# Kernel optimization log

Hardware: AMD Instinct MI355X
Metric: run time of the kernel (lower is better)

The kernel has to match this reference:

```python
import math
import jax, jax.numpy as jnp
from jax import lax

D_MODEL = 2048
BATCH = 4
SEQ = 2048
DEPTH = 2
DEC_BATCH = 128
DEC_SEQ = 4

N_EVEN = (DEPTH + 1) // 2
N_ODD = DEPTH // 2
PLE_DIM = 256
D_FF = 4 * D_MODEL
CONV_W = 4
CHUNK = 64
LN_EPS = 1e-5
RMS_EPS = 1e-6
DN_ALPHA = (2 * DEPTH) ** 0.25
DN_BETA = (8 * DEPTH) ** -0.25

A_HEADS = D_MODEL // 256
A_DK = 128
A_DV = 128
A_QK = A_HEADS * A_DK
A_V = A_HEADS * A_DV
LRU_W = D_MODEL // 2
B_BLOCKS = 8
B_BW = LRU_W // B_BLOCKS
LRU_C = 8.0
CONV_CH = 2 * A_QK + A_V + LRU_W
PROJ_E = CONV_CH + A_V + LRU_W + 2 * A_HEADS
MIX_E = A_V + LRU_W
C_HEADS = D_MODEL // 256
C_DK = 128
C_DV = 256
C_QK = C_HEADS * C_DK
C_V = C_HEADS * C_DV
PROJ_O = 2 * C_QK + 2 * C_V + 2 * C_HEADS


F32 = jnp.float32


def layer_norm(x, g, b):
    xf = x.astype(F32)
    mu = jnp.mean(xf, -1, keepdims=True)
    var = jnp.mean(jnp.square(xf - mu), -1, keepdims=True)
    return ((xf - mu) * lax.rsqrt(var + LN_EPS) * g.astype(F32) + b.astype(F32)).astype(x.dtype)


def rms_norm(x, w):
    xf = x.astype(F32)
    return xf * lax.rsqrt(jnp.mean(xf * xf, -1, keepdims=True) + RMS_EPS) * w.astype(F32)


def l2_normalize(x):
    xf = x.astype(F32)
    return xf * lax.rsqrt(jnp.sum(xf * xf, -1, keepdims=True) + 1e-6)


def causal_conv(u, buf, w, b):
    T = u.shape[1]
    full = jnp.concatenate([buf.astype(u.dtype), u], axis=1)
    out = sum(full[:, j:j + T] * w[j] for j in range(CONV_W)) + b
    return out, full[:, T:]


def to_chunks(x, L):
    B, T, H = x.shape[:3]
    x = x.reshape((B, T // L, L, H) + x.shape[3:])
    return jnp.moveaxis(x, (1, 3), (0, 2))


def from_chunks(x):
    x = jnp.moveaxis(x, (0, 2), (1, 3))
    B, NC, L, H = x.shape[:4]
    return x.reshape((B, NC * L, H) + x.shape[4:])


def gated_delta_rule(q, k, v, g, beta, s0, L):
    qc, kc, vc = (to_chunks(t.astype(F32), L) for t in (q, k, v))
    gc = jnp.cumsum(to_chunks(g.astype(F32), L), axis=-1)
    bc = to_chunks(beta.astype(F32), L)
    idx = jnp.arange(L)
    tril = idx[:, None] >= idx[None, :]
    decay = jnp.exp(jnp.where(tril, gc[..., :, None] - gc[..., None, :], -jnp.inf))
    kb = kc * bc[..., None]
    m_strict = jnp.where(idx[:, None] > idx[None, :],
                         jnp.einsum('nbhid,nbhjd->nbhij', kb, kc) * decay, 0.0)
    eye = jnp.eye(L, dtype=F32)
    t_inv = lax.linalg.triangular_solve(eye + m_strict, jnp.broadcast_to(eye, m_strict.shape),
                                        left_side=True, lower=True)
    u = jnp.einsum('nbhij,nbhjd->nbhid', t_inv, vc * bc[..., None])
    w = jnp.einsum('nbhij,nbhjd->nbhid', t_inv, kb * jnp.exp(gc)[..., None])
    qk = jnp.einsum('nbhid,nbhjd->nbhij', qc, kc) * decay

    def step(s, xs):
        q_i, k_i, u_i, w_i, qk_i, g_i = xs
        v_new = u_i - jnp.einsum('bhik,bhkv->bhiv', w_i, s)
        o = (jnp.einsum('bhik,bhkv->bhiv', q_i * jnp.exp(g_i)[..., None], s)
             + jnp.einsum('bhij,bhjv->bhiv', qk_i, v_new))
        g_last = g_i[..., -1:]
        s = (s * jnp.exp(g_last)[..., None]
             + jnp.einsum('bhik,bhiv->bhkv', k_i * jnp.exp(g_last - g_i)[..., None], v_new))
        return s, o

    s_fin, o = lax.scan(step, s0.astype(F32), (qc, kc, u, w, qk, gc))
    return from_chunks(o), s_fin


def rg_lru(x, r_pre, i_pre, lam, h0):
    log_a = -LRU_C * jax.nn.sigmoid(r_pre.astype(F32)) * jax.nn.softplus(-lam.astype(F32))
    a = jnp.exp(log_a)
    bx = jnp.sqrt(-jnp.expm1(2.0 * log_a)) * jax.nn.sigmoid(i_pre.astype(F32)) * x.astype(F32)
    bx = bx.at[:, 0].add(a[:, 0] * h0.astype(F32))

    def combine(left, right):
        a1, b1 = left
        a2, b2 = right
        return a1 * a2, a2 * b1 + b2

    _, h = lax.associative_scan(combine, (a, bx), axis=1)
    return h, h[:, -1]


def mlstm_chunked(q, k, v, ig, fg, c0, n0, m0, L):
    qc, kc, vc = (to_chunks(t.astype(F32), L) for t in (q, k, v))
    igc = to_chunks(ig.astype(F32), L)
    bcum = jnp.cumsum(jax.nn.log_sigmoid(to_chunks(fg.astype(F32), L)), axis=-1)
    idx = jnp.arange(L)
    tril = idx[:, None] >= idx[None, :]
    d_intra = jnp.where(tril, bcum[..., :, None] - bcum[..., None, :] + igc[..., None, :], -jnp.inf)
    g_end = bcum[..., -1:] - bcum + igc
    qk = jnp.einsum('nbhtk,nbhsk->nbhts', qc, kc)

    def step(carry, xs):
        c, n, m = carry
        q_i, k_i, v_i, b_i, d_i, ge_i, qk_i = xs
        inter = b_i + m[..., None]
        m_t = jnp.maximum(inter, jnp.max(d_i, -1))
        e = jnp.exp(inter - m_t)
        s = qk_i * jnp.exp(d_i - m_t[..., None])
        num = (e[..., None] * jnp.einsum('bhtk,bhvk->bhtv', q_i, c)
               + jnp.einsum('bhts,bhsv->bhtv', s, v_i))
        den = e * jnp.einsum('bhtk,bhk->bht', q_i, n) + jnp.sum(s, -1)
        h = num / jnp.maximum(jnp.abs(den), jnp.exp(-m_t))[..., None]
        b_last = b_i[..., -1]
        m_new = jnp.maximum(b_last + m, jnp.max(ge_i, -1))
        sc = jnp.exp(b_last + m - m_new)
        w_s = jnp.exp(ge_i - m_new[..., None])
        c = sc[..., None, None] * c + jnp.einsum('bhs,bhsv,bhsk->bhvk', w_s, v_i, k_i)
        n = sc[..., None] * n + jnp.einsum('bhs,bhsk->bhk', w_s, k_i)
        return (c, n, m_new), h

    (c, n, m), h = lax.scan(step, (c0.astype(F32), n0.astype(F32), m0.astype(F32)),
                            (qc, kc, vc, bcum, d_intra, g_end, qk))
    return from_chunks(h), c, n, m


def delta_lru_mixer(x, conv_buf, s_delta, h_lru, w_in, w_conv, b_conv, a_log, dt_bias, norm_w,
                    w_r, b_r, w_i, b_i, lam, w_out, L):
    B, T, _ = x.shape
    proj = x @ w_in
    s1 = CONV_CH
    s2 = s1 + A_V
    s3 = s2 + LRU_W
    s4 = s3 + A_HEADS
    conv_in, z, gate, a_pre, b_pre = jnp.split(proj, [s1, s2, s3, s4], axis=-1)
    conv_out, conv_new = causal_conv(conv_in, conv_buf, w_conv, b_conv)
    q, k, v, xr = jnp.split(conv_out, [A_QK, 2 * A_QK, 2 * A_QK + A_V], axis=-1)
    q = l2_normalize(jax.nn.silu(q).reshape(B, T, A_HEADS, A_DK)) * (A_DK ** -0.5)
    k = l2_normalize(jax.nn.silu(k).reshape(B, T, A_HEADS, A_DK))
    v = jax.nn.silu(v).reshape(B, T, A_HEADS, A_DV)
    g = -jnp.exp(a_log.astype(F32)) * jax.nn.softplus(a_pre.astype(F32) + dt_bias.astype(F32))
    beta = jax.nn.sigmoid(b_pre.astype(F32))
    o, s_new = gated_delta_rule(q, k, v, g, beta, s_delta, L)
    y_a = (rms_norm(o, norm_w) * jax.nn.silu(z.reshape(B, T, A_HEADS, A_DV).astype(F32))).reshape(B, T, A_V)
    xb = xr.reshape(B, T, B_BLOCKS, B_BW)
    r_pre = jnp.einsum('btnc,ncd->btnd', xb, w_r).reshape(B, T, LRU_W) + b_r
    i_pre = jnp.einsum('btnc,ncd->btnd', xb, w_i).reshape(B, T, LRU_W) + b_i
    h, h_last = rg_lru(xr, r_pre, i_pre, lam, h_lru)
    y_b = h * jax.nn.gelu(gate.astype(F32))
    y = jnp.concatenate([y_a, y_b], axis=-1).astype(x.dtype) @ w_out
    return y, conv_new, s_new, h_last


def mlstm_mixer(x, c0, n0, m0, w_in, b_ig, b_fg, norm_w, w_out, L):
    B, T, _ = x.shape
    proj = x @ w_in
    cuts = [C_QK, 2 * C_QK, 2 * C_QK + C_V, 2 * C_QK + 2 * C_V, 2 * C_QK + 2 * C_V + C_HEADS]
    q, k, v, o_pre, ig, fg = jnp.split(proj, cuts, axis=-1)
    q = q.reshape(B, T, C_HEADS, C_DK)
    k = k.reshape(B, T, C_HEADS, C_DK) * (C_DK ** -0.5)
    v = v.reshape(B, T, C_HEADS, C_DV)
    ig = ig.astype(F32) + b_ig.astype(F32)
    fg = fg.astype(F32) + b_fg.astype(F32)
    h, c, n, m = mlstm_chunked(q, k, v, ig, fg, c0, n0, m0, L)
    y = rms_norm(h, norm_w.reshape(C_HEADS, C_DV)) * jax.nn.sigmoid(o_pre.reshape(B, T, C_HEADS, C_DV).astype(F32))
    y = y.reshape(B, T, C_V).astype(x.dtype) @ w_out
    return y, c, n, m


def run_trunk(x, p, conv, delta, lru, mc, mn, mm, W):
    T = x.shape[1]
    L = math.gcd(T, CHUNK)
    conv_o, delta_o, lru_o, mc_o, mn_o, mm_o = [], [], [], [], [], []
    for layer in range(DEPTH):
        j = layer // 2
        if layer % 2 == 0:
            mix, cb, sd, hl = delta_lru_mixer(
                x, conv[j], delta[j], lru[j], W['w_in_e'][j], W['w_conv_e'][j], W['b_conv_e'][j],
                W['a_log_e'][j], W['dt_bias_e'][j], W['delta_norm_e'][j], W['lru_wr_e'][j],
                W['lru_br_e'][j], W['lru_wi_e'][j], W['lru_bi_e'][j], W['lru_lambda_e'][j],
                W['w_out_e'][j], L)
            conv_o.append(cb)
            delta_o.append(sd)
            lru_o.append(hl)
        else:
            mix, c, n, m = mlstm_mixer(
                x, mc[j], mn[j], mm[j], W['w_in_o'][j], W['b_ig_o'][j], W['b_fg_o'][j],
                W['mlstm_norm_o'][j], W['w_out_o'][j], L)
            mc_o.append(c)
            mn_o.append(n)
            mm_o.append(m)
        h = layer_norm(DN_ALPHA * x + mix.astype(x.dtype), W['ln1_g'][layer], W['ln1_b'][layer])
        ff = jnp.square(jax.nn.relu(h @ W['w_up'][layer])) @ W['w_down'][layer]
        h = layer_norm(DN_ALPHA * h + ff, W['ln2_g'][layer], W['ln2_b'][layer])
        gate = jax.nn.sigmoid((h @ W['w_ple_gate'][layer]).astype(F32))
        x = (h.astype(F32) + gate * (p[layer] @ W['w_ple'][layer]).astype(F32)).astype(x.dtype)
    return (x, jnp.stack(conv_o), jnp.stack(delta_o), jnp.stack(lru_o),
            jnp.stack(mc_o), jnp.stack(mn_o), jnp.stack(mm_o))


def setup_inputs(seed: int = 0) -> dict:
    key = jax.random.key(seed)
    ks = iter(jax.random.split(key, 48))

# ... rest of the reference not shown
```

## Files before the change

kernel.hip:

```cpp
#include <hip/hip_runtime.h>
#include <hip/hip_cooperative_groups.h>
#include <cstdio>
#include <cstdint>
namespace cg = cooperative_groups;

#ifndef PROBE_MASK
#define PROBE_MASK 0
#endif
#define PROBE_P (-1)
#define PROBE_SUB 0
#ifndef MK_N_LAUNCHES
#define MK_N_LAUNCHES 1
#endif

namespace pg8 {
#define PG8_LAS __attribute__((address_space(3)))
typedef unsigned short bf16_t;
typedef short bf16x8 __attribute__((ext_vector_type(8)));
typedef float f32x4 __attribute__((ext_vector_type(4)));
typedef unsigned u32x4 __attribute__((ext_vector_type(4)));
constexpr int BM = 256, BK = 64, HALF = 128, HTB = HALF * BK * 2, STAGE_BYTES = 8 * HTB, NXCD = 8, WGM = 8;

__host__ __device__ __forceinline__ int lds_byte(int r, int c) { const int st = (r >> 4) * 2 + (c >> 5), rr = r & 15, cc = c & 31, ob = rr * 64 + cc * 2; return st * 1024 + (ob ^ (((ob >> 9) & 1) << 5)); }
__host__ __device__ __forceinline__ void stage_rc(int b, int& R, int& C) { const int st = b / 1024, sb = b % 1024, swz = sb ^ (((sb >> 9) & 1) << 5); R = (st >> 1) * 16 + swz / 64; C = (st & 1) * 32 + (swz % 64) / 2; }
// ... 46 lines not shown
__device__ __forceinline__ void store_chunk(const f32x4 (&acc)[2][2][4][2], const Unit& u, float* C1, int ldc, int wr, int wc, int fr, int fq) {
    const int row0 = u.pm * BM + wr * 64 + fr, col0 = u.pn * BM + wc * 32 + 8 * fq; float* Cb = C1 + ((long)(u.dst - 1) * 512 - 8192) * (long)ldc;
#pragma unroll
    for (int ai = 0; ai < 2; ++ai)
#pragma unroll
        for (int m = 0; m < 4; ++m) { float* rowp = Cb + (size_t)(row0 + ai * HALF + m * 16) * ldc + col0;
#pragma unroll
            for (int bj = 0; bj < 2; ++bj) { *(f32x4*)(rowp + bj * HALF) = acc[ai][bj][m][0]; *(f32x4*)(rowp + bj * HALF + 4) = acc[ai][bj][m][1]; } }
}
struct EpiLnStat {
    static constexpr bool PERM = true, AFTER_DRAIN = false;
    bf16_t* VB; float* ST; const bf16_t* resid; float* C1; int ldc; int mrows; float alpha;
    __device__ __forceinline__ void operator()(const f32x4 (&acc)[2][2][4][2], const Unit& u, int wr, int wc, int fr, int fq) const {
        if (u.dst) { store_chunk(acc, u, C1, ldc, wr, wc, fr, fq); return; }
        const int row0 = u.pm * BM + wr * 64 + fr, col0 = u.pn * BM + wc * 32 + 8 * fq;
#pragma unroll
        for (int ai = 0; ai < 2; ++ai)
#pragma unroll
            for (int m = 0; m < 4; ++m) { const int row = row0 + ai * HALF + m * 16; float s = 0.f, ss = 0.f;
#pragma unroll
                for (int bj = 0; bj < 2; ++bj) { const size_t off = (size_t)row * ldc + col0 + bj * HALF; const u32x4 r = *(const u32x4*)(resid + off);
                    f32x4 v0 = acc[ai][bj][m][0], v1 = acc[ai][bj][m][1];
                    v0[0] += alpha * pg_bflo(r.x); v0[1] += alpha * pg_bfhi(r.x); v0[2] += alpha * pg_bflo(r.y); v0[3] += alpha * pg_bfhi(r.y);
                    v1[0] += alpha * pg_bflo(r.z); v1[1] += alpha * pg_bfhi(r.z); v1[2] += alpha * pg_bflo(r.w); v1[3] += alpha * pg_bfhi(r.w);
                    s += ((v0[0] + v0[1]) + (v0[2] + v0[3])) + ((v1[0] + v1[1]) + (v1[2] + v1[3]));
                    ss += ((v0[0] * v0[0] + v0[1] * v0[1]) + (v0[2] * v0[2] + v0[3] * v0[3])) + ((v1[0] * v1[0] + v1[1] * v1[1]) + (v1[2] * v1[2] + v1[3] * v1[3]));
                    u32x4 w; w.x = cvt_pk_bf16(v0[0], v0[1]); w.y = cvt_pk_bf16(v0[2], v0[3]); w.z = cvt_pk_bf16(v1[0], v1[1]); w.w = cvt_pk_bf16(v1[2], v1[3]);
                    *(u32x4*)(VB + off) = w; }
                s += __shfl_xor(s, 16); s += __shfl_xor(s, 32); ss += __shfl_xor(ss, 16); ss += __shfl_xor(ss, 32);
                if (fq == 0) { float* sp = ST + (((size_t)u.pn * mrows + row) * 4 + wc) * 2; sp[0] = s; sp[1] = ss; } }
    }
};
struct EpiCombine {
    static constexpr bool PERM = true, AFTER_DRAIN = false;
    const bf16_t* h2; const bf16_t* pw; bf16_t* xb; float* outf; float* C1; int ldc;
    __device__ __forceinline__ void operator()(const f32x4 (&acc)[2][2][4][2], const Unit& u, int wr, int wc, int fr, int fq) const {
        if (u.dst) { store_chunk(acc, u, C1, ldc, wr, wc, fr, fq); return; }
        const int row0 = u.pm * BM + wr * 64 + fr, col0 = u.pn * BM + wc * 32 + 8 * fq;
#pragma unroll
        for (int ai = 0; ai < 2; ++ai)
#pragma unroll
            for (int m = 0; m < 4; ++m) { const int row = row0 + ai * HALF + m * 16;
#pragma unroll
                for (int bj = 0; bj < 2; ++bj) { const size_t off = (size_t)row * ldc + col0 + bj * HALF; const u32x4 hh = *(const u32x4*)(h2 + off), pp = *(const u32x4*)(pw + off);
                    const f32x4 a0 = acc[ai][bj][m][0], a1 = acc[ai][bj][m][1]; f32x4 o0, o1;
                    o0[0] = pg_bflo(hh.x) + pg_bflo(pp.x) / (1.f + __expf(-a0[0])); o0[1] = pg_bfhi(hh.x) + pg_bfhi(pp.x) / (1.f + __expf(-a0[1]));
                    o0[2] = pg_bflo(hh.y) + pg_bflo(pp.y) / (1.f + __expf(-a0[2])); o0[3] = pg_bfhi(hh.y) + pg_bfhi(pp.y) / (1.f + __expf(-a0[3]));
                    o1[0] = pg_bflo(hh.z) + pg_bflo(pp.z) / (1.f + __expf(-a1[0])); o1[1] = pg_bfhi(hh.z) + pg_bfhi(pp.z) / (1.f + __expf(-a1[1]));
                    o1[2] = pg_bflo(hh.w) + pg_bflo(pp.w) / (1.f + __expf(-a1[2])); o1[3] = pg_bfhi(hh.w) + pg_bfhi(pp.w) / (1.f + __expf(-a1[3]));
                    u32x4 w; w.x = cvt_pk_bf16(o0[0], o0[1]); w.y = cvt_pk_bf16(o0[2], o0[3]); w.z = cvt_pk_bf16(o1[0], o1[1]); w.w = cvt_pk_bf16(o1[2], o1[3]);
                    *(u32x4*)(xb + off) = w;
                    if (outf) { *(f32x4*)(outf + off) = o0; *(f32x4*)(outf + off + 4) = o1; } } }
    }
};
template <int ACT> struct EpiBf16 {
    static constexpr bool PERM = true, AFTER_DRAIN = false;
    bf16_t* O; int ldc; float* gates; int gate_pn;
    __device__ __forceinline__ void operator()(const f32x4 (&acc)[2][2][4][2], const Unit& u, int wr, int wc, int fr, int fq) const {
        const int row0 = u.pm * BM + wr * 64 + fr; const int col0 = u.pn * BM + wc * 32 + 8 * fq;
// ... 300 lines not shown
    const int nblk = d.Npad / 32, kb = d.item / nblk, nb = d.item % nblk, k0 = 64 * kb, n0 = 32 * nb;
    const int r = lane >> 3, c4 = lane & 7;
#pragma unroll
    for (int i = 0; i < 8; ++i) { LAS float* q = scr + (8 * i + r) * 33 + 4 * c4; q[0] = v[i].x; q[1] = v[i].y; q[2] = v[i].z; q[3] = v[i].w; }
    LDS_WAIT(); asm volatile("" ::: "memory");
    const int c = lane & 7;
#pragma unroll
    for (int j = 0; j < 4; ++j) { const int n = (lane >> 3) + 8 * j; const LAS float* s = scr + (8 * c) * 33 + n;
        v4u o; o.x = pk2(s[0 * 33], s[1 * 33]); o.y = pk2(s[2 * 33], s[3 * 33]); o.z = pk2(s[4 * 33], s[5 * 33]); o.w = pk2(s[6 * 33], s[7 * 33]);
        *(v4u*)(d.WT + (size_t)(n0 + n) * d.K + k0 + 8 * c) = o; }
    LDS_WAIT(); asm volatile("" ::: "memory");
}
__device__ __forceinline__ void p0_transpose_item(const float* W, int K, int N, int Npad, bf16* WT, LAS float* scr, int item, int lane) {
    const TDesc d{W, WT, K, N, Npad, item}; f32x4 v[8]; t_load(d, lane, v); t_finish(d, scr, lane, v);
}
__device__ __forceinline__ void row_to_bf16(const float* src, bf16* dst, int n, int lane) {
    for (int j = 0; j < n / 256; ++j) { const f32x4 v = *(const f32x4*)(src + j * 256 + lane * 4); v2u o; o.x = pk2(v.x, v.y); o.y = pk2(v.z, v.w); *(v2u*)(dst + j * 256 + lane * 4) = o; }
}

namespace cv { constexpr int I_IN = (D / 64) * (NPROJ_PAD / 32), I_SQ = (D / 64) * (D / 32), I_UP = (D / 64) * (FF / 32), I_DN = (FF / 64) * (D / 32), I_PL = (PLE / 64) * (D / 32);
               constexpr int N_FIRST = I_IN + I_PL + 128, N_REST = I_IN + 2 * I_SQ + 2 * I_UP + 2 * I_DN + I_PL + 2 * I_SQ;
               constexpr int R_IN0 = 6200;
               constexpr int R_G1 = I_SQ + I_UP + I_SQ + I_IN + I_SQ + I_PL + I_SQ;
               constexpr int R_IN1 = R_G1 + I_UP;
               constexpr int R_SCAN = R_IN1 - 6200;
               constexpr int R_UP0 = R_IN1 + I_DN;
               static_assert(R_UP0 + I_DN == N_REST && R_SCAN > R_G1 && R_SCAN > R_IN0, "conversion ranges"); }
__device__ __forceinline__ void convert_first_item(ArgsP a, LAS float* scr, int r, int lane) {
    unsigned char* ws = a->ws;
    if (r < cv::I_IN) { p0_transpose_item(a->in[I_WINE], D, NPROJ, NPROJ_PAD, (bf16*)(ws + WS_WINE), scr, r, lane); return; } r -= cv::I_IN;
    if (r < cv::I_PL) { p0_transpose_item(a->in[I_WPLE], PLE, D, D, (bf16*)(ws + WS_WPLE), scr, r, lane); return; } r -= cv::I_PL;
    { const int mat = r / 64, blk = (r / 8) & 7; p0_transpose_item(a->in[mat == 0 ? I_LWR : I_LWI] + (size_t)blk * 16384, 128, 128, 128, (bf16*)(ws + WS_LRUW) + (size_t)(mat * 8 + blk) * 16384, scr, r % 8, lane); }
}
__device__ __forceinline__ TDesc decode_rest(ArgsP a, int r) {
// ... 20 lines not shown
            t_finish(dA, scr, lane, vA);
            if (!hasB) break;
            it = itB + nw; const bool hasA = it < last;
            if (hasA) { dA = decode_rest(a, it); t_load(dA, lane, vA); }
            t_finish(dB, scr, lane, vB);
            if (!hasA) break;
        } }
}
__device__ __forceinline__ void phase_convert(ArgsP a, LAS unsigned char* lds, int gw, int NGW, int wave, int lane) {
    unsigned char* ws = a->ws;
    LAS float* scr = (LAS float*)(lds + wave * 16384);
    for (int it = gw; it < cv::N_FIRST; it += NGW) convert_first_item(a, scr, it, lane);
    bf16* xb = (bf16*)(ws + WS_XB);
    for (int m = gw; m < M; m += NGW) {
        const float* src = m < MP ? a->in[I_XP] + (size_t)m * D : a->in[I_XS] + (size_t)(m - MP) * D;
        row_to_bf16(src, xb + (size_t)m * D, D, lane);
    }
    bf16* pb = (bf16*)(ws + WS_PB);
    for (int r = gw; r < 2 * M; r += NGW) {
        const int l = r / M, m = r % M;
        const float* src = m < MP ? a->in[I_PP] + ((size_t)l * MP + m) * PLE : a->in[I_PS] + ((size_t)l * MS + (m - MP)) * PLE;
        row_to_bf16(src, pb + (size_t)r * PLE, PLE, lane);
    }
}

__device__ __forceinline__ float conv_in(const bf16* proj, int row0, int tq, int ch, const float* cstate) {
    if (tq >= 0) return bf2f(proj[(size_t)(row0 + tq) * NPROJ_PAD + ch]);
    return cstate ? cstate[(3 + tq) * 4096 + ch] : 0.f;
}
__device__ __forceinline__ float conv4(const bf16* proj, int row0, int t, int ch, const float* cstate, const float* wconv, const float* bconv) {
    float acc = bconv[ch];
#pragma unroll
    for (int j = 0; j < 4; ++j) acc += wconv[j * 4096 + ch] * conv_in(proj, row0, t - 3 + j, ch, cstate);
    return acc;
}

__device__ __forceinline__ void delta_rec_item(ArgsP a, LAS unsigned char* lds, int row0, int T, int h, const float* cstate, const float* S0, float* Sout, const int tid) {
// ... 55 lines not shown
__device__ __forceinline__ void lru_rec_item(ArgsP a, LAS unsigned char* lds, int row0, int T, int n, const float* cstate, const float* h0, float* hout, const int tid) {
    const int d = tid & 127, part = tid >> 7;
    const bf16* proj = (const bf16*)(a->ws + WS_PROJ); bf16* mix = (bf16*)(a->ws + WS_MIX);
    const float* wconv = a->in[I_WCONV]; const float* bconv = a->in[I_BCONV];
    const float* wr = a->in[I_LWR] + (size_t)n * 16384; const float* wi = a->in[I_LWI] + (size_t)n * 16384;
    LAS float* xr = (LAS float*)lds;
    LAS float* red = xr + 512;
    const int chn = n * 128 + d;
    float hst = h0 ? h0[chn] : 0.f;
    const float br = a->in[I_LBR][chn], bi = a->in[I_LBI][chn], spl = softplusf(-a->in[I_LLAM][chn]);
#pragma unroll 1
    for (int t0 = 0; t0 < T; t0 += 4) {
        { const int tok = tid >> 7; xr[tok * 128 + d] = conv4(proj, row0, t0 + tok, 3072 + chn, cstate, wconv, bconv); }
        __syncthreads();
        float ar[4] = {0.f, 0.f, 0.f, 0.f}, ai[4] = {0.f, 0.f, 0.f, 0.f};
#pragma unroll 4
        for (int cc = 0; cc < 32; ++cc) { const int c = part * 32 + cc; const float w1 = wr[c * 128 + d], w2 = wi[c * 128 + d];
#pragma unroll
        for (int tok = 0; tok < 4; ++tok) { const float x = xr[tok * 128 + c]; ar[tok] += x * w1; ai[tok] += x * w2; } }
#pragma unroll
        for (int tok = 0; tok < 4; ++tok) { red[((tok * 2 + 0) * 4 + part) * 128 + d] = ar[tok]; red[((tok * 2 + 1) * 4 + part) * 128 + d] = ai[tok]; }
        __syncthreads();
        if (part == 0) {
    #pragma unroll 1
        for (int tok = 0; tok < 4; ++tok) {
                const int row = row0 + t0 + tok;
                float rp = br, ip = bi;
#pragma unroll
                for (int p = 0; p < 4; ++p) { rp += red[((tok * 2 + 0) * 4 + p) * 128 + d]; ip += red[((tok * 2 + 1) * 4 + p) * 128 + d]; }
                const float log_a = -8.f * sigm(rp) * spl;
                const float av = fexp(log_a);
// ... 135 lines not shown
        bf16* hl = (bf16*)(ws + WS_LRU_HL) + ((size_t)item * 64 + t) * 128 + sub * 16; bf16* pp = (bf16*)(ws + WS_LRU_P) + ((size_t)item * 64 + t) * 128 + sub * 16;
        const LAS float* sh = obH + t * 132 + sub * 16; const LAS float* sp = obP + t * 132 + sub * 16;
        v4u o0, o1;
        o0.x = pk2(sh[0], sh[1]); o0.y = pk2(sh[2], sh[3]); o0.z = pk2(sh[4], sh[5]); o0.w = pk2(sh[6], sh[7]); o1.x = pk2(sh[8], sh[9]); o1.y = pk2(sh[10], sh[11]); o1.z = pk2(sh[12], sh[13]); o1.w = pk2(sh[14], sh[15]);
        *(v4u*)hl = o0; *(v4u*)(hl + 8) = o1;
        o0.x = pk2(sp[0], sp[1]); o0.y = pk2(sp[2], sp[3]); o0.z = pk2(sp[4], sp[5]); o0.w = pk2(sp[6], sp[7]); o1.x = pk2(sp[8], sp[9]); o1.y = pk2(sp[10], sp[11]); o1.z = pk2(sp[12], sp[13]); o1.w = pk2(sp[14], sp[15]);
        *(v4u*)pp = o0; *(v4u*)(pp + 8) = o1;
    }
    __syncthreads();
}
__device__ __forceinline__ void lru_out_item(ArgsP a, LAS unsigned char* lds, int item, const int tid) {
    const int c = item & 31, n = (item >> 5) & 7, b = item >> 8;
    unsigned char* ws = a->ws;
    LAS float* carry = (LAS float*)lds;
    if (tid < 128) { float cr = 0.f; const float* e = (const float*)(ws + WS_LRU_END) + (size_t)(item - c) * 256;
        for (int k = 0; k < c; ++k) cr = e[k * 256 + 128 + tid] + e[k * 256 + tid] * cr;
        carry[tid] = cr; }
    __syncthreads();
    const int t = tid >> 3, sub = tid & 7, d0 = sub * 16, row = b * TP + 64 * c + t;
    const bf16* hl = (const bf16*)(ws + WS_LRU_HL) + ((size_t)item * 64 + t) * 128 + d0; const bf16* pp = (const bf16*)(ws + WS_LRU_P) + ((size_t)item * 64 + t) * 128 + d0;
    const bf16* gp = (const bf16*)(ws + WS_PROJ) + (size_t)row * NPROJ_PAD + 5120 + n * 128 + d0;
    const v4u h0 = *(const v4u*)hl, h1 = *(const v4u*)(hl + 8), p0 = *(const v4u*)pp, p1 = *(const v4u*)(pp + 8), g0 = *(const v4u*)gp, g1 = *(const v4u*)(gp + 8);
    const unsigned hu[8] = {h0.x, h0.y, h0.z, h0.w, h1.x, h1.y, h1.z, h1.w}, pu[8] = {p0.x, p0.y, p0.z, p0.w, p1.x, p1.y, p1.z, p1.w}, gu[8] = {g0.x, g0.y, g0.z, g0.w, g1.x, g1.y, g1.z, g1.w};
    float hv[16]; unsigned ou[8];
#pragma unroll
    for (int i = 0; i < 8; ++i) { hv[2 * i] = bflo(hu[i]) + bflo(pu[i]) * carry[d0 + 2 * i]; hv[2 * i + 1] = bfhi(hu[i]) + bfhi(pu[i]) * carry[d0 + 2 * i + 1];
        ou[i] = pk2(hv[2 * i] * gelu_tanh(bflo(gu[i])), hv[2 * i + 1] * gelu_tanh(bfhi(gu[i]))); }
    bf16* mp = (bf16*)(ws + WS_MIX) + (size_t)row * D + 1024 + n * 128 + d0;
    *(v4u*)mp = (v4u){ou[0], ou[1], ou[2], ou[3]}; *(v4u*)(mp + 8) = (v4u){ou[4], ou[5], ou[6], ou[7]};
    if (c == 31 && t == 63) { float* o = a->out + O_LRUP + (size_t)b * 1024 + n * 128 + d0;
#pragma unroll
// ... 3 lines not shown


__device__ __forceinline__ void conv16_load(const bf16* proj, int b, int tseq, int ch0, v4u (&u)[8]) {
#pragma unroll
    for (int j = 0; j < 4; ++j) { const int tt = tseq - 3 + j;
        if (tt >= 0) { const bf16* pr = proj + (size_t)(b * TP + tt) * NPROJ_PAD + ch0; u[2 * j] = *(const v4u*)pr; u[2 * j + 1] = *(const v4u*)(pr + 8); }
        else { u[2 * j] = (v4u){0u, 0u, 0u, 0u}; u[2 * j + 1] = (v4u){0u, 0u, 0u, 0u}; } }
}
__device__ __forceinline__ void conv16_compute(const v4u (&u)[8], const float* wconv, const float* bconv, int ch0, float (&x)[16]) {
#pragma unroll
    for (int i = 0; i < 4; ++i) { const f32x4 bb = *(const f32x4*)(bconv + ch0 + 4 * i); x[4 * i] = bb.x; x[4 * i + 1] = bb.y; x[4 * i + 2] = bb.z; x[4 * i + 3] = bb.w; }
#pragma unroll
    for (int j = 0; j < 4; ++j) { const unsigned uu[8] = {u[2 * j].x, u[2 * j].y, u[2 * j].z, u[2 * j].w, u[2 * j + 1].x, u[2 * j + 1].y, u[2 * j + 1].z, u[2 * j + 1].w};
#pragma unroll
        for (int i = 0; i < 4; ++i) { const f32x4 ww = *(const f32x4*)(wconv + j * 4096 + ch0 + 4 * i);
            x[4 * i] += ww.x * bflo(uu[2 * i]); x[4 * i + 1] += ww.y * bfhi(uu[2 * i]); x[4 * i + 2] += ww.z * bflo(uu[2 * i + 1]); x[4 * i + 3] += ww.w * bfhi(uu[2 * i + 1]); } }
}
__device__ __forceinline__ void conv16_prompt(const bf16* proj, const float* wconv, const float* bconv, int b, int tseq, int ch0, float (&x)[16]) {
    v4u u[8]; conv16_load(proj, b, tseq, ch0, u); conv16_compute(u, wconv, bconv, ch0, x);
}
__device__ __forceinline__ void st16_bf16(LAS bf16* p, const float (&x)[16]) {
    v4u o0, o1; o0.x = pk2(x[0], x[1]); o0.y = pk2(x[2], x[3]); o0.z = pk2(x[4], x[5]); o0.w = pk2(x[6], x[7]); o1.x = pk2(x[8], x[9]); o1.y = pk2(x[10], x[11]); o1.z = pk2(x[12], x[13]); o1.w = pk2(x[14], x[15]);
    *(LAS v4u*)p = o0; *(LAS v4u*)(p + 8) = o1;
}
__device__ __forceinline__ v2u pack4(const f32x4 v) { v2u o; o.x = pk2(v.x, v.y); o.y = pk2(v.z, v.w); return o; }
__device__ __forceinline__ bf16x8 zero8() { return (bf16x8){0, 0, 0, 0, 0, 0, 0, 0}; }

__device__ __forceinline__ void delta_prep_item(ArgsP a, LAS unsigned char* lds, int item, const int tid) {
    const int c = item & 31, h = (item >> 5) & 7, b = item >> 8;
    const int lane = tid & 63, w = __builtin_amdgcn_readfirstlane(tid >> 6), fr = lane & 15, fq = lane >> 4;
// ... 302 lines not shown
#undef ML_LOAD
#undef ML_STEP
#pragma unroll
    for (int vb = 0; vb < 2; ++vb) *(f32x4*)(a->out + O_MCP + ((size_t)chain * 256 + 32 * vs + 16 * vb + fr) * 128 + 16 * w + 4 * fq) = acc[vb];
    if (vs == 0) { if (tid < 128) a->out[O_MNP + (size_t)chain * 128 + tid] = nst; if (tid == 0) a->out[O_MMP + chain] = m; }
    __syncthreads();
}

__device__ __forceinline__ void mlstm_out_item(ArgsP a, LAS unsigned char* lds, int item, const int tid) {
    const int c = item & 31, h = (item >> 5) & 7, b = item >> 8, row0 = b * TP + 64 * c;
    const int lane = tid & 63, w = __builtin_amdgcn_readfirstlane(tid >> 6), fr = lane & 15, fq = lane >> 4;
    unsigned char* ws = a->ws;
    const bf16* proj = (const bf16*)(ws + WS_PROJ); const float* gates = (const float*)(ws + WS_GATES);
    LAS bf16* VT = (LAS bf16*)lds;
    LAS float* ssq = (LAS float*)(lds + 36864);
    const float mc = ((const float*)(ws + WS_MM))[item];
    float av, Mt, et, em;
    { const float ig = gates[(size_t)(row0 + lane) * 16 + h] + a->in[I_BIG][h], lf = logsigf(gates[(size_t)(row0 + lane) * 16 + 8 + h] + a->in[I_BFG][h]);
      const float bcum = wave_incl_sum(lf, lane); av = ig - bcum; Mt = fmaxf(mc, wave_incl_max(av, lane)); et = fexp(mc - Mt); em = fexp(-(bcum + Mt)); }
    {
        v4u vu[4];
#pragma unroll
        for (int i = 0; i < 4; ++i) vu[i] = *(const v4u*)(proj + (size_t)(row0 + lane) * NPROJ_PAD + 2048 + h * 256 + 8 * (w + 8 * i));
#pragma unroll
        for (int i = 0; i < 4; ++i) { const unsigned uu[4] = {vu[i].x, vu[i].y, vu[i].z, vu[i].w}; const int vr = 8 * (w + 8 * i);
#pragma unroll
            for (int e = 0; e < 4; ++e) { VT[(vr + 2 * e) * 72 + lane] = (bf16)(uu[e] & 0xffffu); VT[(vr + 2 * e + 1) * 72 + lane] = (bf16)(uu[e] >> 16); } } }
    const int tb = w & 3, half = w >> 2, t = 16 * tb + fr;
    bf16x8 qf[4]; float qn = 0.f;
#pragma unroll
    for (int ks = 0; ks < 4; ++ks) { const v4u u = *(const v4u*)(proj + (size_t)(row0 + t) * NPROJ_PAD + h * 128 + 32 * ks + 8 * fq); qf[ks] = __builtin_bit_cast(bf16x8, u);
        const float* np = (const float*)(ws + WS_MN) + (size_t)item * 128 + 32 * ks + 8 * fq; const f32x4 n0 = *(const f32x4*)np, n1 = *(const f32x4*)(np + 4);
        qn += bflo(u.x) * n0.x + bfhi(u.x) * n0.y + bflo(u.y) * n0.z + bfhi(u.y) * n0.w + bflo(u.z) * n1.x + bfhi(u.z) * n1.y + bflo(u.w) * n1.z + bfhi(u.w) * n1.w; }
    qn += __shfl_xor(qn, 16); qn += __shfl_xor(qn, 32);
    const float Mtt = __shfl(Mt, t), ett = __shfl(et, t), emt = __shfl(em, t);
    const bf16* cs = (const bf16*)(ws + WS_MC) + (size_t)item * 256 * 128;
    v4u kfr[4][4];
#pragma unroll
    for (int sb = 0; sb < 4; ++sb) if (sb <= tb) {
#pragma unroll
        for (int ks = 0; ks < 4; ++ks) kfr[sb][ks] = *(const v4u*)(proj + (size_t)(row0 + 16 * sb + fr) * NPROJ_PAD + 1024 + h * 128 + 32 * ks + 8 * fq); }
    v2u smp[4]; float rowsum = 0.f;
#pragma unroll
    for (int sb = 0; sb < 4; ++sb) { smp[sb] = (v2u){0u, 0u};
        if (sb <= tb) { f32x4 qk = (f32x4){0.f, 0.f, 0.f, 0.f};
#pragma unroll
            for (int ks = 0; ks < 4; ++ks) qk = MFMA32(__builtin_bit_cast(bf16x8, kfr[sb][ks]), qf[ks], qk);
            f32x4 sm;
#pragma unroll
            for (int j = 0; j < 4; ++j) { const int s = 16 * sb + 4 * fq + j; const float as = __shfl(av, s); sm[j] = (s <= t) ? qk[j] * 0.08838834764831845f * fexp(as - Mtt) : 0.f; rowsum += sm[j]; }
            smp[sb] = pack4(sm); } }
    rowsum += __shfl_xor(rowsum, 16); rowsum += __shfl_xor(rowsum, 32);
    const float hden = 1.f / fmaxf(fabsf(ett * qn + rowsum), emt);
    const v4u s0u = (v4u){smp[0].x, smp[0].y, smp[1].x, smp[1].y}, s1u = (v4u){smp[2].x, smp[2].y, smp[3].x, smp[3].y};
    const bf16x8 sf0 = __builtin_bit_cast(bf16x8, s0u), sf1 = __builtin_bit_cast(bf16x8, s1u);
    v4u cfr[4][4];
// ... 134 lines not shown
#pragma unroll 1
    for (int it = vcu; it < 1024; it += G) delta_prep_item(a, lds, it, tid);
#pragma unroll 1
    for (int r = 0; r < 1 + ((PROBE_SUB >> 1) & 1); ++r)
#pragma unroll 1
    for (int it = vcu; it < 1024; it += G) lru_prep_item(a, lds, it, tid);
#pragma unroll 1
    for (int r = 0; r < 1 + ((PROBE_SUB >> 2) & 1); ++r)
#pragma unroll 1
    for (int j = vcu; j < 1024; j += G) { const int b = j >> 3, hn = j & 7; delta_rec_item(a, lds, MP + b * TS, TS, hn, a->in[I_SCONV] + (size_t)b * 3 * 4096, a->in[I_SDELTA] + (size_t)j * 16384, a->out + O_DELTAS + (size_t)j * 16384, tid); }
#pragma unroll 1
    for (int r = 0; r < 1 + ((PROBE_SUB >> 3) & 1); ++r)
#pragma unroll 1
    for (int j = vcu; j < 1024; j += G) { const int b = j >> 3, hn = j & 7; lru_rec_item(a, lds, MP + b * TS, TS, hn, a->in[I_SCONV] + (size_t)b * 3 * 4096, a->in[I_SLRU] + (size_t)b * 1024, a->out + O_LRUS + (size_t)b * 1024, tid); }
    const bf16* proj = (const bf16*)(a->ws + WS_PROJ);
    const int nconv = (BP + BS) * 3 * 4096;
    for (int i = vcu * NTHR + tid; i < nconv; i += G * NTHR) {
        const int ch = i & 4095, rj = i >> 12, j = rj % 3, b = rj / 3;
        if (b < BP) a->out[O_CONVP + (size_t)(b * 3 + j) * 4096 + ch] = bf2f(proj[(size_t)(b * TP + TP - 3 + j) * NPROJ_PAD + ch]);
        else { const int bs = b - BP; a->out[O_CONVS + (size_t)(bs * 3 + j) * 4096 + ch] = bf2f(proj[(size_t)(MP + bs * TS + 1 + j) * NPROJ_PAD + ch]); }
    }
}
__device__ __forceinline__ void phase_mixer_even_b(ArgsP a, LAS unsigned char* lds, int vcu, int G, const int tid) {
    const int w = __builtin_amdgcn_readfirstlane(tid >> 6);
    if (w == 0) { for (int it = vcu; it < 256; it += G) delta_scan_wave(a, it >> 3, it & 7, tid & 63); }
    else { LAS float* scr = (LAS float*)(lds + w * 16384);
        convert_range(a, scr, cv::R_IN0, cv::R_SCAN, vcu * 7 + (w - 1), G * 7, tid & 63); }
}
__device__ __forceinline__ void phase_mixer_even_c(ArgsP a, LAS unsigned char* lds, int vcu, int G, const int tid) {
    const int w = tid >> 6;
#pragma unroll 1
    for (int it = vcu; it < 512; it += G) delta_out_wave(a, 2 * it + (w >> 2), w & 3, tid & 63);
#pragma unroll 1
    for (int it = vcu; it < 1024; it += G) lru_out_item(a, lds, it, tid);
    for (int chain = vcu; chain < 32; chain += G) {
        const float* src = (const float*)(a->ws + WS_DF) + (size_t)chain * 16384; float* dst = a->out + O_DELTAP + (size_t)chain * 16384;
        for (int e = tid; e < 16384; e += NTHR) { const int dk = e >> 7, dv = e & 127;
            dst[e] = src[((((dv >> 4) * 8 + (dk >> 4)) * 64 + ((dk >> 2) & 3) * 16 + (dv & 15)) << 2) + (dk & 3)]; }
    }
}
__device__ __forceinline__ void phase_mixer_odd(ArgsP a, LAS unsigned char* lds, int vcu, int G, const int tid) {
#pragma unroll 1
    for (int r = 0; r < 1 + ((PROBE_SUB >> 4) & 1); ++r)
#pragma unroll 1
    for (int it = vcu; it < 256; it += G) mlstm_scan_item(a, lds, it >> 3, it & 7, tid);
#pragma unroll 1
    for (int r = 0; r < 1 + ((PROBE_SUB >> 5) & 1); ++r)
    {
        f32x4 cA[2][4][2], cB[2][4][2]; int j = vcu;
        if (j < 1024) { mlstm_sample_load(a, j, tid, cA);
#pragma unroll 1
            for (;;) {
                const int jB = j + G; const bool hasB = jB < 1024;
// ... 190 lines not shown
```

Measured before the change: 2.623 ms.

## Prefetch epilogue operands, vectorize state copies, and batch loads across helpers

Several unrelated local memory-level tweaks go in at once. The LN-stat and combine GEMM epilogues software-pipeline their residual and gate operand loads one row ahead. row_to_bf16 becomes templated and issues all nontemporal loads before converting, and the mLSTM sample item hoists its V, Q, normaliser and K loads ahead of the gate scan. The conv-state and delta-state output copies are vectorized, the LRU carry chain is fully unrolled with predicated loads, one loop unroll factor is raised, and an unused LDS conv helper is added. These aim to hide global load latency and cut scalar memory traffic, at the cost of higher register pressure that could lower occupancy.

```diff
diff --git a/kernel.hip b/kernel.hip
--- a/kernel.hip
+++ b/kernel.hip
@@ -84,12 +84,17 @@
     __device__ __forceinline__ void operator()(const f32x4 (&acc)[2][2][4][2], const Unit& u, int wr, int wc, int fr, int fq) const {
         if (u.dst) { store_chunk(acc, u, C1, ldc, wr, wc, fr, fq); return; }
         const int row0 = u.pm * BM + wr * 64 + fr, col0 = u.pn * BM + wc * 32 + 8 * fq;
-#pragma unroll
-        for (int ai = 0; ai < 2; ++ai)
-#pragma unroll
-            for (int m = 0; m < 4; ++m) { const int row = row0 + ai * HALF + m * 16; float s = 0.f, ss = 0.f;
-#pragma unroll
-                for (int bj = 0; bj < 2; ++bj) { const size_t off = (size_t)row * ldc + col0 + bj * HALF; const u32x4 r = *(const u32x4*)(resid + off);
+        u32x4 rq[2];
+#pragma unroll
+        for (int bj = 0; bj < 2; ++bj) rq[bj] = *(const u32x4*)(resid + (size_t)(row0) * ldc + col0 + bj * HALF);
+#pragma unroll
+        for (int idx = 0; idx < 8; ++idx) { const int ai = idx >> 2, m = idx & 3; const int row = row0 + ai * HALF + m * 16; float s = 0.f, ss = 0.f;
+                u32x4 rc[2] = {rq[0], rq[1]};
+                if (idx + 1 < 8) { const int nrow = row0 + ((idx + 1) >> 2) * HALF + ((idx + 1) & 3) * 16;
+#pragma unroll
+                    for (int bj = 0; bj < 2; ++bj) rq[bj] = *(const u32x4*)(resid + (size_t)nrow * ldc + col0 + bj * HALF); }
+#pragma unroll
+                for (int bj = 0; bj < 2; ++bj) { const size_t off = (size_t)row * ldc + col0 + bj * HALF; const u32x4 r = rc[bj];
                     f32x4 v0 = acc[ai][bj][m][0], v1 = acc[ai][bj][m][1];
                     v0[0] += alpha * pg_bflo(r.x); v0[1] += alpha * pg_bfhi(r.x); v0[2] += alpha * pg_bflo(r.y); v0[3] += alpha * pg_bfhi(r.y);
                     v1[0] += alpha * pg_bflo(r.z); v1[1] += alpha * pg_bfhi(r.z); v1[2] += alpha * pg_bflo(r.w); v1[3] += alpha * pg_bfhi(r.w);
@@ -107,12 +112,17 @@
     __device__ __forceinline__ void operator()(const f32x4 (&acc)[2][2][4][2], const Unit& u, int wr, int wc, int fr, int fq) const {
         if (u.dst) { store_chunk(acc, u, C1, ldc, wr, wc, fr, fq); return; }
         const int row0 = u.pm * BM + wr * 64 + fr, col0 = u.pn * BM + wc * 32 + 8 * fq;
-#pragma unroll
-        for (int ai = 0; ai < 2; ++ai)
-#pragma unroll
-            for (int m = 0; m < 4; ++m) { const int row = row0 + ai * HALF + m * 16;
-#pragma unroll
-                for (int bj = 0; bj < 2; ++bj) { const size_t off = (size_t)row * ldc + col0 + bj * HALF; const u32x4 hh = *(const u32x4*)(h2 + off), pp = *(const u32x4*)(pw + off);
+        u32x4 hq[2], pq[2];
+#pragma unroll
+        for (int bj = 0; bj < 2; ++bj) { const size_t o0 = (size_t)row0 * ldc + col0 + bj * HALF; hq[bj] = *(const u32x4*)(h2 + o0); pq[bj] = *(const u32x4*)(pw + o0); }
+#pragma unroll
+        for (int idx = 0; idx < 8; ++idx) { const int ai = idx >> 2, m = idx & 3; const int row = row0 + ai * HALF + m * 16;
+                u32x4 hc[2] = {hq[0], hq[1]}, pc[2] = {pq[0], pq[1]};
+                if (idx + 1 < 8) { const int nrow = row0 + ((idx + 1) >> 2) * HALF + ((idx + 1) & 3) * 16;
+#pragma unroll
+                    for (int bj = 0; bj < 2; ++bj) { const size_t on = (size_t)nrow * ldc + col0 + bj * HALF; hq[bj] = *(const u32x4*)(h2 + on); pq[bj] = *(const u32x4*)(pw + on); } }
+#pragma unroll
+                for (int bj = 0; bj < 2; ++bj) { const size_t off = (size_t)row * ldc + col0 + bj * HALF; const u32x4 hh = hc[bj], pp = pc[bj];
                     const f32x4 a0 = acc[ai][bj][m][0], a1 = acc[ai][bj][m][1]; f32x4 o0, o1;
                     o0[0] = pg_bflo(hh.x) + pg_bflo(pp.x) / (1.f + __expf(-a0[0])); o0[1] = pg_bfhi(hh.x) + pg_bfhi(pp.x) / (1.f + __expf(-a0[1]));
                     o0[2] = pg_bflo(hh.y) + pg_bflo(pp.y) / (1.f + __expf(-a0[2])); o0[3] = pg_bfhi(hh.y) + pg_bfhi(pp.y) / (1.f + __expf(-a0[3]));
@@ -443,10 +453,13 @@
 __device__ __forceinline__ void p0_transpose_item(const float* W, int K, int N, int Npad, bf16* WT, LAS float* scr, int item, int lane) {
     const TDesc d{W, WT, K, N, Npad, item}; f32x4 v[8]; t_load(d, lane, v); t_finish(d, scr, lane, v);
 }
-__device__ __forceinline__ void row_to_bf16(const float* src, bf16* dst, int n, int lane) {
-    for (int j = 0; j < n / 256; ++j) { const f32x4 v = *(const f32x4*)(src + j * 256 + lane * 4); v2u o; o.x = pk2(v.x, v.y); o.y = pk2(v.z, v.w); *(v2u*)(dst + j * 256 + lane * 4) = o; }
-}
-
+template <int N> __device__ __forceinline__ void row_to_bf16(const float* src, bf16* dst, int lane) {
+    f32x4 v[N / 256];
+#pragma unroll
+    for (int j = 0; j < N / 256; ++j) v[j] = __builtin_nontemporal_load((const f32x4*)(src + j * 256 + lane * 4));
+#pragma unroll
+    for (int j = 0; j < N / 256; ++j) { v2u o; o.x = pk2(v[j].x, v[j].y); o.y = pk2(v[j].z, v[j].w); *(v2u*)(dst + j * 256 + lane * 4) = o; }
+}
 namespace cv { constexpr int I_IN = (D / 64) * (NPROJ_PAD / 32), I_SQ = (D / 64) * (D / 32), I_UP = (D / 64) * (FF / 32), I_DN = (FF / 64) * (D / 32), I_PL = (PLE / 64) * (D / 32);
                constexpr int N_FIRST = I_IN + I_PL + 128, N_REST = I_IN + 2 * I_SQ + 2 * I_UP + 2 * I_DN + I_PL + 2 * I_SQ;
                constexpr int R_IN0 = 6200;
@@ -497,13 +510,13 @@
     bf16* xb = (bf16*)(ws + WS_XB);
     for (int m = gw; m < M; m += NGW) {
         const float* src = m < MP ? a->in[I_XP] + (size_t)m * D : a->in[I_XS] + (size_t)(m - MP) * D;
-        row_to_bf16(src, xb + (size_t)m * D, D, lane);
+        row_to_bf16<D>(src, xb + (size_t)m * D, lane);
     }
     bf16* pb = (bf16*)(ws + WS_PB);
     for (int r = gw; r < 2 * M; r += NGW) {
         const int l = r / M, m = r % M;
         const float* src = m < MP ? a->in[I_PP] + ((size_t)l * MP + m) * PLE : a->in[I_PS] + ((size_t)l * MS + (m - MP)) * PLE;
-        row_to_bf16(src, pb + (size_t)r * PLE, PLE, lane);
+        row_to_bf16<PLE>(src, pb + (size_t)r * PLE, lane);
     }
 }
 
@@ -589,7 +602,7 @@
         { const int tok = tid >> 7; xr[tok * 128 + d] = conv4(proj, row0, t0 + tok, 3072 + chn, cstate, wconv, bconv); }
         __syncthreads();
         float ar[4] = {0.f, 0.f, 0.f, 0.f}, ai[4] = {0.f, 0.f, 0.f, 0.f};
-#pragma unroll 4
+#pragma unroll 16
         for (int cc = 0; cc < 32; ++cc) { const int c = part * 32 + cc; const float w1 = wr[c * 128 + d], w2 = wi[c * 128 + d];
 #pragma unroll
         for (int tok = 0; tok < 4; ++tok) { const float x = xr[tok * 128 + c]; ar[tok] += x * w1; ai[tok] += x * w2; } }
@@ -755,7 +768,11 @@
     unsigned char* ws = a->ws;
     LAS float* carry = (LAS float*)lds;
     if (tid < 128) { float cr = 0.f; const float* e = (const float*)(ws + WS_LRU_END) + (size_t)(item - c) * 256;
-        for (int k = 0; k < c; ++k) cr = e[k * 256 + 128 + tid] + e[k * 256 + tid] * cr;
+        float pv[31], hv_[31];
+#pragma unroll
+        for (int k = 0; k < 31; ++k) { const bool on = k < c; pv[k] = on ? e[k * 256 + tid] : 1.f; hv_[k] = on ? e[k * 256 + 128 + tid] : 0.f; }
+#pragma unroll
+        for (int k = 0; k < 31; ++k) cr = hv_[k] + pv[k] * cr;
         carry[tid] = cr; }
     __syncthreads();
     const int t = tid >> 3, sub = tid & 7, d0 = sub * 16, row = b * TP + 64 * c + t;
@@ -789,6 +806,15 @@
     for (int j = 0; j < 4; ++j) { const unsigned uu[8] = {u[2 * j].x, u[2 * j].y, u[2 * j].z, u[2 * j].w, u[2 * j + 1].x, u[2 * j + 1].y, u[2 * j + 1].z, u[2 * j + 1].w};
 #pragma unroll
         for (int i = 0; i < 4; ++i) { const f32x4 ww = *(const f32x4*)(wconv + j * 4096 + ch0 + 4 * i);
+            x[4 * i] += ww.x * bflo(uu[2 * i]); x[4 * i + 1] += ww.y * bfhi(uu[2 * i]); x[4 * i + 2] += ww.z * bflo(uu[2 * i + 1]); x[4 * i + 3] += ww.w * bfhi(uu[2 * i + 1]); } }
+}
+__device__ __forceinline__ void conv16_compute_lds(const v4u (&u)[8], const LAS float* cw, int c0, float (&x)[16]) {
+#pragma unroll
+    for (int i = 0; i < 4; ++i) { const f32x4 bb = *(const LAS f32x4*)(cw + 4 * 128 + c0 + 4 * i); x[4 * i] = bb.x; x[4 * i + 1] = bb.y; x[4 * i + 2] = bb.z; x[4 * i + 3] = bb.w; }
+#pragma unroll
+    for (int j = 0; j < 4; ++j) { const unsigned uu[8] = {u[2 * j].x, u[2 * j].y, u[2 * j].z, u[2 * j].w, u[2 * j + 1].x, u[2 * j + 1].y, u[2 * j + 1].z, u[2 * j + 1].w};
+#pragma unroll
+        for (int i = 0; i < 4; ++i) { const f32x4 ww = *(const LAS f32x4*)(cw + j * 128 + c0 + 4 * i);
             x[4 * i] += ww.x * bflo(uu[2 * i]); x[4 * i + 1] += ww.y * bfhi(uu[2 * i]); x[4 * i + 2] += ww.z * bflo(uu[2 * i + 1]); x[4 * i + 3] += ww.w * bfhi(uu[2 * i + 1]); } }
 }
 __device__ __forceinline__ void conv16_prompt(const bf16* proj, const float* wconv, const float* bconv, int b, int tseq, int ch0, float (&x)[16]) {
@@ -1121,32 +1147,34 @@
     const bf16* proj = (const bf16*)(ws + WS_PROJ); const float* gates = (const float*)(ws + WS_GATES);
     LAS bf16* VT = (LAS bf16*)lds;
     LAS float* ssq = (LAS float*)(lds + 36864);
+    const int tb = w & 3, half = w >> 2, t = 16 * tb + fr;
+    v4u vu[4];
+#pragma unroll
+    for (int i = 0; i < 4; ++i) vu[i] = *(const v4u*)(proj + (size_t)(row0 + lane) * NPROJ_PAD + 2048 + h * 256 + 8 * (w + 8 * i));
+    v4u qu[4]; f32x4 nv[4][2];
+#pragma unroll
+    for (int ks = 0; ks < 4; ++ks) { qu[ks] = *(const v4u*)(proj + (size_t)(row0 + t) * NPROJ_PAD + h * 128 + 32 * ks + 8 * fq);
+        const float* np = (const float*)(ws + WS_MN) + (size_t)item * 128 + 32 * ks + 8 * fq; nv[ks][0] = *(const f32x4*)np; nv[ks][1] = *(const f32x4*)(np + 4); }
+    v4u kfr[4][4];
+#pragma unroll
+    for (int sb = 0; sb < 4; ++sb) if (sb <= tb) {
+#pragma unroll
+        for (int ks = 0; ks < 4; ++ks) kfr[sb][ks] = *(const v4u*)(proj + (size_t)(row0 + 16 * sb + fr) * NPROJ_PAD + 1024 + h * 128 + 32 * ks + 8 * fq); }
     const float mc = ((const float*)(ws + WS_MM))[item];
     float av, Mt, et, em;
     { const float ig = gates[(size_t)(row0 + lane) * 16 + h] + a->in[I_BIG][h], lf = logsigf(gates[(size_t)(row0 + lane) * 16 + 8 + h] + a->in[I_BFG][h]);
       const float bcum = wave_incl_sum(lf, lane); av = ig - bcum; Mt = fmaxf(mc, wave_incl_max(av, lane)); et = fexp(mc - Mt); em = fexp(-(bcum + Mt)); }
-    {
-        v4u vu[4];
-#pragma unroll
-        for (int i = 0; i < 4; ++i) vu[i] = *(const v4u*)(proj + (size_t)(row0 + lane) * NPROJ_PAD + 2048 + h * 256 + 8 * (w + 8 * i));
-#pragma unroll
-        for (int i = 0; i < 4; ++i) { const unsigned uu[4] = {vu[i].x, vu[i].y, vu[i].z, vu[i].w}; const int vr = 8 * (w + 8 * i);
-#pragma unroll
-            for (int e = 0; e < 4; ++e) { VT[(vr + 2 * e) * 72 + lane] = (bf16)(uu[e] & 0xffffu); VT[(vr + 2 * e + 1) * 72 + lane] = (bf16)(uu[e] >> 16); } } }
-    const int tb = w & 3, half = w >> 2, t = 16 * tb + fr;
+#pragma unroll
+    for (int i = 0; i < 4; ++i) { const unsigned uu[4] = {vu[i].x, vu[i].y, vu[i].z, vu[i].w}; const int vr = 8 * (w + 8 * i);
+#pragma unroll
+        for (int e = 0; e < 4; ++e) { VT[(vr + 2 * e) * 72 + lane] = (bf16)(uu[e] & 0xffffu); VT[(vr + 2 * e + 1) * 72 + lane] = (bf16)(uu[e] >> 16); } }
     bf16x8 qf[4]; float qn = 0.f;
 #pragma unroll
-    for (int ks = 0; ks < 4; ++ks) { const v4u u = *(const v4u*)(proj + (size_t)(row0 + t) * NPROJ_PAD + h * 128 + 32 * ks + 8 * fq); qf[ks] = __builtin_bit_cast(bf16x8, u);
-        const float* np = (const float*)(ws + WS_MN) + (size_t)item * 128 + 32 * ks + 8 * fq; const f32x4 n0 = *(const f32x4*)np, n1 = *(const f32x4*)(np + 4);
+    for (int ks = 0; ks < 4; ++ks) { const v4u u = qu[ks]; qf[ks] = __builtin_bit_cast(bf16x8, u); const f32x4 n0 = nv[ks][0], n1 = nv[ks][1];
         qn += bflo(u.x) * n0.x + bfhi(u.x) * n0.y + bflo(u.y) * n0.z + bfhi(u.y) * n0.w + bflo(u.z) * n1.x + bfhi(u.z) * n1.y + bflo(u.w) * n1.z + bfhi(u.w) * n1.w; }
     qn += __shfl_xor(qn, 16); qn += __shfl_xor(qn, 32);
     const float Mtt = __shfl(Mt, t), ett = __shfl(et, t), emt = __shfl(em, t);
     const bf16* cs = (const bf16*)(ws + WS_MC) + (size_t)item * 256 * 128;
-    v4u kfr[4][4];
-#pragma unroll
-    for (int sb = 0; sb < 4; ++sb) if (sb <= tb) {
-#pragma unroll
-        for (int ks = 0; ks < 4; ++ks) kfr[sb][ks] = *(const v4u*)(proj + (size_t)(row0 + 16 * sb + fr) * NPROJ_PAD + 1024 + h * 128 + 32 * ks + 8 * fq); }
     v2u smp[4]; float rowsum = 0.f;
 #pragma unroll
     for (int sb = 0; sb < 4; ++sb) { smp[sb] = (v2u){0u, 0u};
@@ -1311,11 +1339,14 @@
 #pragma unroll 1
     for (int j = vcu; j < 1024; j += G) { const int b = j >> 3, hn = j & 7; lru_rec_item(a, lds, MP + b * TS, TS, hn, a->in[I_SCONV] + (size_t)b * 3 * 4096, a->in[I_SLRU] + (size_t)b * 1024, a->out + O_LRUS + (size_t)b * 1024, tid); }
     const bf16* proj = (const bf16*)(a->ws + WS_PROJ);
-    const int nconv = (BP + BS) * 3 * 4096;
-    for (int i = vcu * NTHR + tid; i < nconv; i += G * NTHR) {
-        const int ch = i & 4095, rj = i >> 12, j = rj % 3, b = rj / 3;
-        if (b < BP) a->out[O_CONVP + (size_t)(b * 3 + j) * 4096 + ch] = bf2f(proj[(size_t)(b * TP + TP - 3 + j) * NPROJ_PAD + ch]);
-        else { const int bs = b - BP; a->out[O_CONVS + (size_t)(bs * 3 + j) * 4096 + ch] = bf2f(proj[(size_t)(MP + bs * TS + 1 + j) * NPROJ_PAD + ch]); }
+    const int npieces = (BP + BS) * 3 * 512;
+    for (int i = vcu * NTHR + tid; i < npieces; i += G * NTHR) {
+        const int c8 = i & 511, rj = i >> 9, j = rj % 3, b = rj / 3;
+        const bf16* src; float* dst;
+        if (b < BP) { src = proj + (size_t)(b * TP + TP - 3 + j) * NPROJ_PAD + 8 * c8; dst = a->out + O_CONVP + (size_t)(b * 3 + j) * 4096 + 8 * c8; }
+        else { const int bs = b - BP; src = proj + (size_t)(MP + bs * TS + 1 + j) * NPROJ_PAD + 8 * c8; dst = a->out + O_CONVS + (size_t)(bs * 3 + j) * 4096 + 8 * c8; }
+        const v4u u = *(const v4u*)src;
+        *(f32x4*)dst = (f32x4){bflo(u.x), bfhi(u.x), bflo(u.y), bfhi(u.y)}; *(f32x4*)(dst + 4) = (f32x4){bflo(u.z), bfhi(u.z), bflo(u.w), bfhi(u.w)};
     }
 }
 __device__ __forceinline__ void phase_mixer_even_b(ArgsP a, LAS unsigned char* lds, int vcu, int G, const int tid) {
@@ -1331,9 +1362,13 @@
 #pragma unroll 1
     for (int it = vcu; it < 1024; it += G) lru_out_item(a, lds, it, tid);
     for (int chain = vcu; chain < 32; chain += G) {
-        const float* src = (const float*)(a->ws + WS_DF) + (size_t)chain * 16384; float* dst = a->out + O_DELTAP + (size_t)chain * 16384;
-        for (int e = tid; e < 16384; e += NTHR) { const int dk = e >> 7, dv = e & 127;
-            dst[e] = src[((((dv >> 4) * 8 + (dk >> 4)) * 64 + ((dk >> 2) & 3) * 16 + (dv & 15)) << 2) + (dk & 3)]; }
+        const f32x4* src = (const f32x4*)(a->ws + WS_DF) + (size_t)chain * 4096; float* dst = a->out + O_DELTAP + (size_t)chain * 16384;
+        f32x4 v[8];
+#pragma unroll
+        for (int i = 0; i < 8; ++i) v[i] = src[tid + 512 * i];
+#pragma unroll
+        for (int i = 0; i < 8; ++i) { const int idx = tid + 512 * i, ln = idx & 63, rb = (idx >> 6) & 7, s8 = idx >> 9; const int dk0 = 16 * rb + 4 * (ln >> 4), dv = 16 * s8 + (ln & 15);
+            dst[(size_t)(dk0 + 0) * 128 + dv] = v[i].x; dst[(size_t)(dk0 + 1) * 128 + dv] = v[i].y; dst[(size_t)(dk0 + 2) * 128 + dv] = v[i].z; dst[(size_t)(dk0 + 3) * 128 + dv] = v[i].w; }
     }
 }
 __device__ __forceinline__ void phase_mixer_odd(ArgsP a, LAS unsigned char* lds, int vcu, int G, const int tid) {
```

Result: no change. 2.592 ms (-1.2%).
